# Performance work log

Hardware: AMD Instinct MI355X
Metric: run time of the kernel (lower is better)

Reference implementation:

```python
"""Two layers of a hybrid decoder trunk with parallel head groups (Hymba-style).

Each layer applies sandwich-normalised sub-layers:
  x = x + RMSNorm_post(W_out [mLSTM | sliding-window GQA with sinks | differential attention](RMSNorm_pre(x) W_in))
  x = x + RMSNorm_post(squared-ReLU MLP(RMSNorm_pre(x)))
One combined input projection W_in supplies the columns of all three head groups.
Every mixer is causal.

Input  x: (BATCH, SEQ, D_MODEL) float32
Output  : (BATCH, SEQ, D_MODEL)
"""
import math
import jax, jax.numpy as jnp
from jax import lax

D_MODEL = 1024
BATCH = 8
SEQ = 8192
DEPTH = 2

HEAD_DIM = 64
M_HEADS = 4
M_DIM = 64
CONV_WIDTH = 4
CHUNK = 128
S_HEADS = 8
S_KV_HEADS = 2
WINDOW = 128
D_HEADS = 4
D_QK = 32
D_V = 64
Q_BLOCK = 128
ROPE_THETA = 10000.0
D_FF = 4 * D_MODEL
EPS = 1e-6

M_WIDTH = M_HEADS * M_DIM
S_WIDTH = S_HEADS * HEAD_DIM
S_KV_WIDTH = S_KV_HEADS * HEAD_DIM
D_QK_WIDTH = D_HEADS * 2 * D_QK
D_WIDTH = D_HEADS * D_V
MIX_WIDTH = M_WIDTH + S_WIDTH + D_WIDTH
SPLIT_SIZES = (M_WIDTH, M_WIDTH, M_WIDTH, M_WIDTH, M_HEADS, M_HEADS,
               S_WIDTH, S_KV_WIDTH, S_KV_WIDTH,
               D_QK_WIDTH, D_QK_WIDTH, D_WIDTH)
IN_WIDTH = sum(SPLIT_SIZES)


def rms_norm(x, g):
    xf = x.astype(jnp.float32)
    y = xf * lax.rsqrt(jnp.mean(xf * xf, axis=-1, keepdims=True) + EPS)
    return (y * g.astype(jnp.float32)).astype(x.dtype)


def rope(x, pos):
    d = x.shape[-1]
    half = d // 2
    inv = ROPE_THETA ** (-jnp.arange(half, dtype=jnp.float32) * 2.0 / d)
    ang = pos.astype(jnp.float32)[:, None] * inv[None, :]
    cos = jnp.cos(ang)[None, :, None, :]
    sin = jnp.sin(ang)[None, :, None, :]
    xf = x.astype(jnp.float32)
    x1, x2 = xf[..., :half], xf[..., half:]
    return jnp.concatenate([x1 * cos - x2 * sin, x2 * cos + x1 * sin], axis=-1).astype(x.dtype)


def split_columns(z):
    parts = []
    start = 0
    for size in SPLIT_SIZES:
        parts.append(z[..., start:start + size])
        start += size
    return parts


def causal_conv(x, w, b):
    K = w.shape[0]
    S = x.shape[1]
    xp = jnp.pad(x, ((0, 0), (K - 1, 0), (0, 0)))
    y = xp[:, 0:S, :] * w[0]
    for j in range(1, K):
        y = y + xp[:, j:j + S, :] * w[j]
    return y + b


def mlstm_chunkwise(q, k, v, i_pre, f_pre):
    """Stabilised mLSTM, chunkwise-parallel. q,k,v: (B,S,H,D); i_pre,f_pre: (B,S,H).
    C_t = f_t C_{t-1} + i_t v_t k_t^T, n_t = f_t n_{t-1} + i_t k_t,
    h~_t = C_t q_t / max(|n_t . q_t|, 1), i_t = exp(i_pre), f_t = sigmoid(f_pre).
    Returns h~: (B,S,H,D) float32."""
    B, S, H, D = q.shape
    L = CHUNK
    nC = S // L
    qf = q.astype(jnp.float32)
    kf = k.astype(jnp.float32) * (D ** -0.5)
    vf = v.astype(jnp.float32)
    logf = jax.nn.log_sigmoid(f_pre.astype(jnp.float32))
    ig = i_pre.astype(jnp.float32)

    def to_chunks(a):
        a = a.reshape((B, nC, L, H) + a.shape[3:])
        return jnp.moveaxis(a, (1, 3), (0, 2))

    causal = jnp.tril(jnp.ones((L, L), dtype=bool))

    def step(carry, xs):
        C, n, m = carry
        qc, kc, vc, ic, fc = xs
        b = jnp.cumsum(fc, axis=-1)
        dmat = b[..., :, None] - b[..., None, :] + ic[..., None, :]
        dmat = jnp.where(causal, dmat, -jnp.inf)
        inter = b + m[..., None]
        m_t = jnp.maximum(inter, jnp.max(dmat, axis=-1))
        w_intra = jnp.exp(dmat - m_t[..., None])
        sc = jnp.einsum('bhtd,bhsd->bhts', qc, kc) * w_intra
        a_inter = jnp.exp(inter - m_t)
        num = (a_inter[..., None] * jnp.einsum('bhvk,bhtk->bhtv', C, qc)
               + jnp.einsum('bhts,bhsv->bhtv', sc, vc))
        den = a_inter * jnp.einsum('bhk,bhtk->bht', n, qc) + jnp.sum(sc, axis=-1)
        h = num / jnp.maximum(jnp.abs(den), jnp.exp(-m_t))[..., None]
        b_last = b[..., -1]
        g = b_last[..., None] - b + ic
        m_new = jnp.maximum(b_last + m, jnp.max(g, axis=-1))
        w_state = jnp.exp(g - m_new[..., None])
        decay = jnp.exp(b_last + m - m_new)
        C_new = decay[..., None, None] * C + jnp.einsum('bhs,bhsv,bhsk->bhvk', w_state, vc, kc)
        n_new = decay[..., None] * n + jnp.einsum('bhs,bhsk->bhk', w_state, kc)
        return (C_new, n_new, m_new), h

    init = (jnp.zeros((B, H, D, D), jnp.float32),
            jnp.zeros((B, H, D), jnp.float32),
            jnp.zeros((B, H), jnp.float32))
    xs = (to_chunks(qf), to_chunks(kf), to_chunks(vf), to_chunks(ig), to_chunks(logf))
    _, h = lax.scan(step, init, xs)
    return jnp.moveaxis(h, (0, 2), (1, 3)).reshape(B, S, H, D)


def sliding_window_gqa(q, k, v, sinks):
    """Causal sliding-window GQA with per-head sink logits, banded blocks of WINDOW queries.
    q: (B,S,Hq,D), k,v: (B,S,Hkv,D), sinks: (Hq,). Key j visible to query t iff 0 <= t-j < WINDOW."""
    B, S, Hq, D = q.shape
    Hkv = k.shape[2]
    G = Hq // Hkv
    W = WINDOW
    nB = S // W
    qb = q.reshape(B, nB, W, Hkv, G, D)

    def band(a):
        ab = a.reshape(B, nB, W, Hkv, D)
        prev = jnp.pad(ab, ((0, 0), (1, 0), (0, 0), (0, 0), (0, 0)))[:, :-1]
        return jnp.concatenate([prev, ab], axis=2)

    kb, vb = band(k), band(v)
    s = jnp.einsum('bnqhgd,bnkhd->bnhgqk', qb, kb).astype(jnp.float32) * (D ** -0.5)
    qpos = jnp.arange(W)[:, None] + W
    kpos = jnp.arange(2 * W)[None, :]
    rel = qpos - kpos
    valid = (rel >= 0) & (rel < W)
    valid = valid[None] & ((jnp.arange(nB)[:, None, None] > 0) | (kpos[None] >= W))
    s = jnp.where(valid[None, :, None, None], s, -jnp.inf)
    sink = sinks.astype(jnp.float32).reshape(Hkv, G)[None, None, :, :, None]
    mx = jnp.maximum(jnp.max(s, axis=-1), sink)
    e = jnp.exp(s - mx[..., None])
    denom = jnp.sum(e, axis=-1) + jnp.exp(sink - mx)
    p = e / denom[..., None]
    o = jnp.einsum('bnhgqk,bnkhd->bnqhgd', p.astype(v.dtype), vb)
    return o.reshape(B, S, Hq, D)


def differential_attention(q, k, v, lam):
    """Causal differential attention over 128-query blocks.
    q,k: (B,S,H,2,Dqk), v: (B,S,H,Dv), lam: scalar. out = (softmax(q1k1) - lam softmax(q2k2)) v."""
    B, S, H, _, Dk = q.shape
    nQ = S // Q_BLOCK
    qb = jnp.moveaxis(q.reshape(B, nQ, Q_BLOCK, H, 2, Dk), 1, 0)
    kpos = jnp.arange(S)

    def block(args):
        qblk, i = args
        s = jnp.einsum('bqhmd,bkhmd->bhmqk', qblk, k).astype(jnp.float32) * (Dk ** -0.5)
        qpos = i * Q_BLOCK + jnp.arange(Q_BLOCK)
        s = jnp.where(kpos[None, :] <= qpos[:, None], s, -jnp.inf)
        p = jax.nn.softmax(s, axis=-1)
        a = p[:, :, 0] - lam * p[:, :, 1]
        return jnp.einsum('bhqk,bkhd->bqhd', a.astype(v.dtype), v)

    o = lax.map(block, (qb, jnp.arange(nQ)))
    return jnp.moveaxis(o, 0, 1).reshape(B, S, H, v.shape[-1])


def hybrid_layer(x, layer_idx, w_in, conv_w, conv_b, i_bias, f_bias, m_norm_g, sinks,
                 lam_q1, lam_k1, lam_q2, lam_k2, sub_g, w_out, w_up, w_down,
                 g_pre_mix, g_post_mix, g_pre_mlp, g_post_mlp):
    B, S, _ = x.shape
    pos = jnp.arange(S)
    h = rms_norm(x, g_pre_mix)
    z = h @ w_in
    mq, mk, mv, mo, mi, mf, sq, sk, sv, dq, dk, dv = split_columns(z)

    qk = jax.nn.silu(causal_conv(jnp.concatenate([mq, mk], axis=-1), conv_w, conv_b))
    m_q = qk[..., :M_WIDTH].reshape(B, S, M_HEADS, M_DIM)
    m_k = qk[..., M_WIDTH:].reshape(B, S, M_HEADS, M_DIM)
    m_v = mv.reshape(B, S, M_HEADS, M_DIM)
    h_m = mlstm_chunkwise(m_q, m_k, m_v, mi + i_bias, mf + f_bias)
    h_m = rms_norm(h_m, m_norm_g.reshape(M_HEADS, M_DIM)).reshape(B, S, M_WIDTH)
    out_m = (jax.nn.sigmoid(mo.astype(jnp.float32)) * h_m).astype(x.dtype)

    s_q = rope(sq.reshape(B, S, S_HEADS, HEAD_DIM), pos)
    s_k = rope(sk.reshape(B, S, S_KV_HEADS, HEAD_DIM), pos)
    s_v = sv.reshape(B, S, S_KV_HEADS, HEAD_DIM)
    out_s = sliding_window_gqa(s_q, s_k, s_v, sinks).reshape(B, S, S_WIDTH)

    d_q = rope(dq.reshape(B, S, D_HEADS * 2, D_QK), pos).reshape(B, S, D_HEADS, 2, D_QK)
    d_k = rope(dk.reshape(B, S, D_HEADS * 2, D_QK), pos).reshape(B, S, D_HEADS, 2, D_QK)
    d_v = dv.reshape(B, S, D_HEADS, D_V)
    lam_init = 0.8 - 0.6 * math.exp(-0.3 * layer_idx)
    lam = (jnp.exp(jnp.sum(lam_q1.astype(jnp.float32) * lam_k1.astype(jnp.float32)))
           - jnp.exp(jnp.sum(lam_q2.astype(jnp.float32) * lam_k2.astype(jnp.float32)))
           + lam_init)
    o_d = differential_attention(d_q, d_k, d_v, lam)
    out_d = (rms_norm(o_d, sub_g) * (1.0 - lam_init)).reshape(B, S, D_WIDTH).astype(x.dtype)

    mix = jnp.concatenate([out_m, out_s.astype(x.dtype), out_d], axis=-1) @ w_out
    x = x + rms_norm(mix, g_post_mix)

    h2 = rms_norm(x, g_pre_mlp)
    u = jnp.square(jax.nn.relu(h2 @ w_up))
    x = x + rms_norm(u @ w_down, g_post_mlp)
    return x


def setup_inputs(seed: int = 0) -> dict:
    key = jax.random.key(seed)
    ks = jax.random.split(key, 21)
    f32 = jnp.float32

    def nrm(k, shape, scale):
        return jax.random.normal(k, shape, f32) * scale

    def gain(k, shape):
        return 1.0 + 0.02 * jax.random.normal(k, shape, f32)

    return {
        'x': jax.random.normal(ks[0], (BATCH, SEQ, D_MODEL), f32),
        'w_in': nrm(ks[1], (DEPTH, D_MODEL, IN_WIDTH), D_MODEL ** -0.5),
        'conv_w': nrm(ks[2], (DEPTH, CONV_WIDTH, 2 * M_WIDTH), CONV_WIDTH ** -0.5),
        'conv_b': nrm(ks[3], (DEPTH, 2 * M_WIDTH), 0.01),
        'i_bias': nrm(ks[4], (DEPTH, M_HEADS), 0.1),
        'f_bias': 3.0 + nrm(ks[5], (DEPTH, M_HEADS), 0.5),
        'm_norm_g': gain(ks[6], (DEPTH, M_WIDTH)),
        'sinks': nrm(ks[7], (DEPTH, S_HEADS), 0.5),
        'lam_q1': nrm(ks[8], (DEPTH, D_QK), 0.1),
        'lam_k1': nrm(ks[9], (DEPTH, D_QK), 0.1),
        'lam_q2': nrm(ks[10], (DEPTH, D_QK), 0.1),
        'lam_k2': nrm(ks[11], (DEPTH, D_QK), 0.1),
        'sub_g': gain(ks[12], (DEPTH, D_V)),
        'w_out': nrm(ks[13], (DEPTH, MIX_WIDTH, D_MODEL), MIX_WIDTH ** -0.5),
        'w_up': nrm(ks[14], (DEPTH, D_MODEL, D_FF), D_MODEL ** -0.5),
        'w_down': nrm(ks[15], (DEPTH, D_FF, D_MODEL), D_FF ** -0.5),
        'g_pre_mix': gain(ks[16], (DEPTH, D_MODEL)),
        'g_post_mix': gain(ks[17], (DEPTH, D_MODEL)),
        'g_pre_mlp': gain(ks[18], (DEPTH, D_MODEL)),
        'g_post_mlp': gain(ks[19], (DEPTH, D_MODEL)),
    }


def reference(x, w_in, conv_w, conv_b, i_bias, f_bias, m_norm_g, sinks,
              lam_q1, lam_k1, lam_q2, lam_k2, sub_g, w_out, w_up, w_down,
              g_pre_mix, g_post_mix, g_pre_mlp, g_post_mlp):
    for l in range(DEPTH):
        x = hybrid_layer(x, l, w_in[l], conv_w[l], conv_b[l], i_bias[l], f_bias[l],
                         m_norm_g[l], sinks[l], lam_q1[l], lam_k1[l], lam_q2[l], lam_k2[l],
                         sub_g[l], w_out[l], w_up[l], w_down[l],
                         g_pre_mix[l], g_post_mix[l], g_pre_mlp[l], g_post_mlp[l])
    return x
```

## Files before the change

kernel.hip:

```cpp
#include <hip/hip_runtime.h>
#include <hip/hip_cooperative_groups.h>
#include <cstdio>
#include <cstdint>
namespace cg = cooperative_groups;

#ifndef PH_MASK
#define PH_MASK 0x3ff
#endif
#ifndef REP_MASK
#define REP_MASK 0
#endif
#ifndef ONE_LAUNCH
#define ONE_LAUNCH 1
#endif

#define LAS __attribute__((address_space(3)))
typedef unsigned short bf16_t;
typedef short bf16x8 __attribute__((ext_vector_type(8)));
typedef short s16x4 __attribute__((ext_vector_type(4)));
typedef float f32x4 __attribute__((ext_vector_type(4)));
typedef float f32x2 __attribute__((ext_vector_type(2)));
typedef float f32x16 __attribute__((ext_vector_type(16)));
typedef unsigned u32x4 __attribute__((ext_vector_type(4)));
typedef unsigned u32x2 __attribute__((ext_vector_type(2)));
// ... 304 lines not shown
    f32x2* rope = (f32x2*)(ws_ + WS_ROPE);
    for (int e = blockIdx.x * NTHREADS + tid; e < SEQ * 32; e += G * NTHREADS) {
        const int pos = e >> 5, i = e & 31;
        const float inv = (float)exp(-(double)i * (9.210340371976184 / 32.0));
        const float ang = (float)pos * inv;
        float c, s; sincos_red((double)ang, c, s);
        rope[e] = (f32x2){c, s};
    }
    bf16_t* XB = (bf16_t*)(ws_ + WS_XB); float* RS = (float*)(ws_ + WS_RS);
    for (int m = gw; m < NTOK; m += NGW) row_to_bf16(P.in[0] + (size_t)m * DM, XB + (size_t)m * DM, RS + m, lane);
}

__device__ __forceinline__ void resid_pass(const Params& P, const float* gpost, bool last, int G) {
    const int tid = otid(), lane = tid & 63, wave = tid >> 6; unsigned char* const ws_ = optr(P.ws);
    const int gw = blockIdx.x * NWAVES + wave, NGW = G * NWAVES;
    const bf16_t* MIX = (const bf16_t*)(ws_ + WS_MIX); bf16_t* XB = (bf16_t*)(ws_ + WS_XB); float* RS = (float*)(ws_ + WS_RS);
    f32x4 gv[2][2];
#pragma unroll
    for (int j = 0; j < 2; ++j) { gv[j][0] = *(const f32x4*)(gpost + 512 * j + 8 * lane); gv[j][1] = *(const f32x4*)(gpost + 512 * j + 8 * lane + 4); }
    for (int m0 = gw; m0 < NTOK; m0 += 2 * NGW) {
        u32x4 mw[2][2], xw[2][2];
#pragma unroll
        for (int q = 0; q < 2; ++q) { const int m = m0 + q * NGW; if (m < NTOK) {
#pragma unroll
            for (int j = 0; j < 2; ++j) { mw[q][j] = *(const u32x4*)(MIX + (size_t)m * DM + 512 * j + 8 * lane); xw[q][j] = *(const u32x4*)(XB + (size_t)m * DM + 512 * j + 8 * lane); } } }
#pragma unroll
        for (int q = 0; q < 2; ++q) { const int m = m0 + q * NGW; if (m < NTOK) {
            f32x4 mv[2][2], bv[2][2]; float s = 0.f;
#pragma unroll
            for (int j = 0; j < 2; ++j) { const u32x4 w = mw[q][j], x = xw[q][j];
                mv[j][0] = (f32x4){bflo(w.x), bfhi(w.x), bflo(w.y), bfhi(w.y)}; mv[j][1] = (f32x4){bflo(w.z), bfhi(w.z), bflo(w.w), bfhi(w.w)};
                bv[j][0] = (f32x4){bflo(x.x), bfhi(x.x), bflo(x.y), bfhi(x.y)}; bv[j][1] = (f32x4){bflo(x.z), bfhi(x.z), bflo(x.w), bfhi(x.w)};
#pragma unroll
                for (int k = 0; k < 2; ++k) s += (mv[j][k].x * mv[j][k].x + mv[j][k].y * mv[j][k].y) + (mv[j][k].z * mv[j][k].z + mv[j][k].w * mv[j][k].w); }
            s = wave_sum(s);
            const float r = 1.f / sqrtf(s * (1.f / DM) + EPS);
            float s2 = 0.f;
#pragma unroll
            for (int j = 0; j < 2; ++j)
#pragma unroll
                for (int k = 0; k < 2; ++k) { bv[j][k] = bv[j][k] + mv[j][k] * r * gv[j][k]; s2 += (bv[j][k].x * bv[j][k].x + bv[j][k].y * bv[j][k].y) + (bv[j][k].z * bv[j][k].z + bv[j][k].w * bv[j][k].w); }
            if (last) {
#pragma unroll
                for (int j = 0; j < 2; ++j) { f32x4* o = (f32x4*)(P.out + (size_t)m * DM + 512 * j + 8 * lane); o[0] = bv[j][0]; o[1] = bv[j][1]; }
            } else {
                s2 = wave_sum(s2);
#pragma unroll
                for (int j = 0; j < 2; ++j) *(u32x4*)(XB + (size_t)m * DM + 512 * j + 8 * lane) = (u32x4){pk2(bv[j][0].x, bv[j][0].y), pk2(bv[j][0].z, bv[j][0].w), pk2(bv[j][1].x, bv[j][1].y), pk2(bv[j][1].z, bv[j][1].w)};
                if (lane == 0) RS[m] = 1.f / sqrtf(s2 * (1.f / DM) + EPS);
            }
        } }
    }
}

__device__ __forceinline__ void mlstm_gates(const bf16_t* Z, size_t t0, int hh, float ib, float fb, LAS float* bc, LAS float* ig, int tid) {
    if (tid < 64) {
        const int lane = tid;
        const bf16_t* g0 = Z + (t0 + 2 * lane) * ZP + ZC_G; const bf16_t* g1 = g0 + ZP;
        const float i0 = bf2f(g0[hh]) + ib, i1 = bf2f(g1[hh]) + ib;
        const float l0 = logsigmoidf_(bf2f(g0[4 + hh]) + fb), l1 = logsigmoidf_(bf2f(g1[4 + hh]) + fb);
        float x = l0 + l1;
#pragma unroll
        for (int o = 1; o < 64; o <<= 1) { const float t = __shfl_up(x, o); if (lane >= o) x += t; }
        bc[2 * lane] = x - l1; bc[2 * lane + 1] = x; ig[2 * lane] = i0; ig[2 * lane + 1] = i1;
    }
}
__device__ __forceinline__ void conv8(const bf16_t* zp, int tseq, const float* cw, const float* cb, int ch, float scale, float (&y)[8]) {
    const f32x4 b0 = *(const f32x4*)(cb + ch), b1 = *(const f32x4*)(cb + ch + 4);
    y[0] = b0[0]; y[1] = b0[1]; y[2] = b0[2]; y[3] = b0[3]; y[4] = b1[0]; y[5] = b1[1]; y[6] = b1[2]; y[7] = b1[3];
#pragma unroll
    for (int j = 0; j < 4; ++j) {
        if (tseq - 3 + j >= 0) {
            const u32x4 w = *(const u32x4*)(zp - (size_t)(3 - j) * ZP);
            const f32x4 c0 = *(const f32x4*)(cw + j * 512 + ch), c1 = *(const f32x4*)(cw + j * 512 + ch + 4);
            y[0] += bflo(w.x) * c0[0]; y[1] += bfhi(w.x) * c0[1]; y[2] += bflo(w.y) * c0[2]; y[3] += bfhi(w.y) * c0[3];
            y[4] += bflo(w.z) * c1[0]; y[5] += bfhi(w.z) * c1[1]; y[6] += bflo(w.w) * c1[2]; y[7] += bfhi(w.w) * c1[3];
        }
    }
#pragma unroll
    for (int i = 0; i < 8; ++i) y[i] = y[i] * sigmoidf_(y[i]) * scale;
}
constexpr int TS128 = 264;
constexpr int RS64 = 144;
__device__ __forceinline__ void mlstm_a_item(const Params& P, int l, int item, lds_t lds) {
    const int tid = otid(), lane = tid & 63, w = tid >> 6, r = lane & 31, h = lane >> 5; unsigned char* const ws_ = optr(P.ws);
    const int c = item & 63, hh = (item >> 6) & 3, b = item >> 8;
    const size_t t0 = (size_t)b * SEQ + (size_t)c * 128;
    const bf16_t* Z = (const bf16_t*)(ws_ + WS_ZB);
    const float* cw = P.in[2] + l * 4 * 512; const float* cb = P.in[3] + l * 512;
    lds_t KT = lds, VT = lds + 64 * TS128; LAS float* bc = (LAS float*)(lds + 2 * 64 * TS128); LAS float* ig = bc + 128; LAS float* wst = ig + 128;
    mlstm_gates(Z, t0, hh, P.in[4][l * 4 + hh], P.in[5][l * 4 + hh], bc, ig, tid);
    __syncthreads();
    const float blast = bc[127];
    if (tid < 128) wst[tid] = __expf(blast - bc[tid] + ig[tid]);
    __syncthreads();
#pragma unroll
    for (int q = 0; q < 2; ++q) {
        const int e = tid + q * 512, s = e >> 3, ch = e & 7;
        float y[8];
        conv8(Z + (t0 + s) * ZP + ZC_MK + hh * 64 + 8 * ch, c * 128 + s, cw, cb, 256 + hh * 64 + 8 * ch, 0.125f, y);
#pragma unroll
        for (int i = 0; i < 8; ++i) *(LAS bf16_t*)(KT + (8 * ch + i) * TS128 + s * 2) = f2bf(y[i]);
        const u32x4 vw = *(const u32x4*)(Z + (t0 + s) * ZP + ZC_MV + hh * 64 + 8 * ch);
        const float ws_ = wst[s];
        const float vv[8] = {bflo(vw.x), bfhi(vw.x), bflo(vw.y), bfhi(vw.y), bflo(vw.z), bfhi(vw.z), bflo(vw.w), bfhi(vw.w)};
#pragma unroll
        for (int i = 0; i < 8; ++i) *(LAS bf16_t*)(VT + (8 * ch + i) * TS128 + s * 2) = f2bf(vv[i] * ws_);
    }
    __syncthreads();
    float* DC = (float*)(ws_ + WS_DC) + (size_t)item * 4096; float* DN = (float*)(ws_ + WS_DN) + (size_t)item * 64; float* DEC = (float*)(ws_ + WS_DEC);
    if (w < 4) {
        const int vt = w >> 1, kt = w & 1;
        f32x16 acc = {};
#pragma unroll
        for (int ks = 0; ks < 8; ++ks) {
            const bf16x8 a = lds16(VT + (32 * vt + r) * TS128 + (16 * ks + 8 * h) * 2);
            const bf16x8 bb = lds16(KT + (32 * kt + r) * TS128 + (16 * ks + 8 * h) * 2);
            acc = MFMA32(a, bb, acc);
        }
#pragma unroll
        for (int i = 0; i < 16; ++i) DC[(32 * vt + crow(i, h)) * 64 + 32 * kt + r] = acc[i];
    } else if (w == 4) {
        float sum = 0.f;
#pragma unroll 4
        for (int s8 = 0; s8 < 16; ++s8) {
            const u32x4 kw = *(const LAS u32x4*)(KT + lane * TS128 + s8 * 16);
            const f32x4 w0 = *(const LAS f32x4*)(wst + 8 * s8), w1 = *(const LAS f32x4*)(wst + 8 * s8 + 4);
            sum += bflo(kw.x) * w0[0] + bfhi(kw.x) * w0[1] + bflo(kw.y) * w0[2] + bfhi(kw.y) * w0[3] + bflo(kw.z) * w1[0] + bfhi(kw.z) * w1[1] + bflo(kw.w) * w1[2] + bfhi(kw.w) * w1[3];
        }
        DN[lane] = sum;
    } else if (w == 5 && lane == 0) DEC[item] = __expf(blast);
    __syncthreads();
}
__device__ __forceinline__ void mlstm_scan(const Params& P, int G) {
    unsigned char* const ws_ = optr(P.ws); const int tid = otid();
    const float* DC = (const float*)(ws_ + WS_DC); const float* DN = (const float*)(ws_ + WS_DN); const float* DEC = (const float*)(ws_ + WS_DEC);
    bf16_t* CS = (bf16_t*)(ws_ + WS_CS); float* NS = (float*)(ws_ + WS_NS);
    for (int ch = blockIdx.x * NTHREADS + tid; ch < 32 * 4160; ch += G * NTHREADS) {
        const int seq = ch / 4160, e = ch % 4160;
        const bool isc = e < 4096; const int k = e - 4096;
        float st = 0.f;
        for (int c0 = 0; c0 < 64; c0 += 16) {
            float dv[16], de[16];
#pragma unroll
            for (int j = 0; j < 16; ++j) { const int it = seq * 64 + c0 + j; de[j] = DEC[it]; dv[j] = isc ? DC[(size_t)it * 4096 + e] : DN[it * 64 + k]; }
#pragma unroll
            for (int j = 0; j < 16; ++j) { const int it = seq * 64 + c0 + j; if (isc) CS[(size_t)it * 4096 + e] = f2bf(st); else NS[it * 64 + k] = st; st = de[j] * st + dv[j]; }
        }
    }
}
__device__ __forceinline__ void mlstm_c_item(const Params& P, int l, int item, lds_t lds) {
    const int tid = otid(), lane = tid & 63, w = tid >> 6, r = lane & 31, h = lane >> 5; unsigned char* const ws_ = optr(P.ws);
    const int c = item & 63, hh = (item >> 6) & 3, b = item >> 8;
    const size_t t0 = (size_t)b * SEQ + (size_t)c * 128;
    const bf16_t* Z = (const bf16_t*)(ws_ + WS_ZB);
    const float* cw = P.in[2] + l * 4 * 512; const float* cb = P.in[3] + l * 512;
    lds_t Qs = lds, Ks = Qs + 128 * RS64, VT = Ks + 128 * RS64, Cs = VT + 64 * TS128, Hs = Cs + 64 * RS64;
    LAS float* bc = (LAS float*)(Hs + 128 * RS64); LAS float* ig = bc + 128; LAS float* ns = ig + 128;
    mlstm_gates(Z, t0, hh, P.in[4][l * 4 + hh], P.in[5][l * 4 + hh], bc, ig, tid);
#pragma unroll
    for (int q = 0; q < 2; ++q) {
        const int e = tid + q * 512, s = e >> 3, ch = e & 7;
        float y[8];
        conv8(Z + (t0 + s) * ZP + ZC_MQ + hh * 64 + 8 * ch, c * 128 + s, cw, cb, hh * 64 + 8 * ch, 1.f, y);
        *(LAS u32x4*)(Qs + s * RS64 + ch * 16) = (u32x4){pk2(y[0], y[1]), pk2(y[2], y[3]), pk2(y[4], y[5]), pk2(y[6], y[7])};
        conv8(Z + (t0 + s) * ZP + ZC_MK + hh * 64 + 8 * ch, c * 128 + s, cw, cb, 256 + hh * 64 + 8 * ch, 0.125f, y);
        *(LAS u32x4*)(Ks + s * RS64 + ch * 16) = (u32x4){pk2(y[0], y[1]), pk2(y[2], y[3]), pk2(y[4], y[5]), pk2(y[6], y[7])};
        const u32x4 vw = *(const u32x4*)(Z + (t0 + s) * ZP + ZC_MV + hh * 64 + 8 * ch);
        const unsigned vv[4] = {vw.x, vw.y, vw.z, vw.w};
#pragma unroll
        for (int i = 0; i < 4; ++i) { *(LAS bf16_t*)(VT + (8 * ch + 2 * i) * TS128 + s * 2) = (bf16_t)(vv[i] & 0xffffu); *(LAS bf16_t*)(VT + (8 * ch + 2 * i + 1) * TS128 + s * 2) = (bf16_t)(vv[i] >> 16); }
    }
    { const int v = tid >> 3, ch = tid & 7; *(LAS u32x4*)(Cs + v * RS64 + ch * 16) = *(const u32x4*)((const bf16_t*)(ws_ + WS_CS) + (size_t)item * 4096 + v * 64 + ch * 8); }
    if (tid < 64) ns[tid] = ((const float*)(ws_ + WS_NS))[item * 64 + tid];
    __syncthreads();
    if (w < 4) {
        const int tt = w, tl = 32 * tt + r;
        bf16x8 qf[4];
#pragma unroll
        for (int ks = 0; ks < 4; ++ks) qf[ks] = lds16(Qs + tl * RS64 + (16 * ks + 8 * h) * 2);
        f32x16 num[2] = {};
#pragma unroll
        for (int vt = 0; vt < 2; ++vt)
#pragma unroll
            for (int ks = 0; ks < 4; ++ks) num[vt] = MFMA32(lds16(Cs + (32 * vt + r) * RS64 + (16 * ks + 8 * h) * 2), qf[ks], num[vt]);
        float nq = 0.f;
#pragma unroll
        for (int ks = 0; ks < 4; ++ks) {
            const u32x4 qw = __builtin_bit_cast(u32x4, qf[ks]);
            const f32x4 n0 = *(const LAS f32x4*)(ns + 16 * ks + 8 * h), n1 = *(const LAS f32x4*)(ns + 16 * ks + 8 * h + 4);
            nq += bflo(qw.x) * n0[0] + bfhi(qw.x) * n0[1] + bflo(qw.y) * n0[2] + bfhi(qw.y) * n0[3] + bflo(qw.z) * n1[0] + bfhi(qw.z) * n1[1] + bflo(qw.w) * n1[2] + bfhi(qw.w) * n1[3];
        }
        nq = swap_add(nq);
        const float bt = bc[tl], eb = __expf(bt);
#pragma unroll
        for (int vt = 0; vt < 2; ++vt)
#pragma unroll
            for (int i = 0; i < 16; ++i) num[vt][i] *= eb;
        float den = 0.f;
        for (int st = 0; st <= tt; ++st) {
            f32x16 S = {};
#pragma unroll
            for (int ks = 0; ks < 4; ++ks) S = MFMA32(lds16(Ks + (32 * st + r) * RS64 + (16 * ks + 8 * h) * 2), qf[ks], S);
#pragma unroll
            for (int i = 0; i < 16; ++i) { const int s = 32 * st + crow(i, h); const float wgt = (s <= tl) ? __expf(bt - bc[s] + ig[s]) : 0.f; S[i] *= wgt; den += S[i]; }
#pragma unroll
            for (int s2 = 0; s2 < 2; ++s2) { const bf16x8 pf = pack8(S, s2);
#pragma unroll
                for (int vt = 0; vt < 2; ++vt) { lds_t vp = VT + (32 * vt + r) * TS128 + (32 * st + 16 * s2 + 4 * h) * 2; num[vt] = MFMA32(lds8x2(vp, vp + 16), pf, num[vt]); } }
        }
        den = swap_add(den) + eb * nq;
        const float dinv = 1.f / fmaxf(fabsf(den), 1.f);
        float ss = 0.f;
#pragma unroll
        for (int vt = 0; vt < 2; ++vt)
#pragma unroll
            for (int i = 0; i < 16; ++i) { num[vt][i] *= dinv; ss += num[vt][i] * num[vt][i]; }
        ss = swap_add(ss);
        const float rn = 1.f / sqrtf(ss * (1.f / 64.f) + EPS);
#pragma unroll
        for (int vt = 0; vt < 2; ++vt)
#pragma unroll
            for (int i = 0; i < 16; ++i) *(LAS bf16_t*)(Hs + tl * RS64 + (32 * vt + crow(i, h)) * 2) = f2bf(num[vt][i] * rn);
    }
    __syncthreads();
    bf16_t* CAT = (bf16_t*)(ws_ + WS_CAT);
    const float* mg = P.in[6] + l * 256 + hh * 64;
#pragma unroll
    for (int q = 0; q < 2; ++q) {
        const int e = tid + q * 512, t = e >> 3, ch = e & 7;
        const u32x4 hw = *(const LAS u32x4*)(Hs + t * RS64 + ch * 16);
        const u32x4 ow = *(const u32x4*)(Z + (t0 + t) * ZP + ZC_MO + hh * 64 + 8 * ch);
        const f32x4 g0 = *(const f32x4*)(mg + 8 * ch), g1 = *(const f32x4*)(mg + 8 * ch + 4);
        u32x4 o;
        o.x = pk2(bflo(hw.x) * g0[0] * sigmoidf_(bflo(ow.x)), bfhi(hw.x) * g0[1] * sigmoidf_(bfhi(ow.x)));
        o.y = pk2(bflo(hw.y) * g0[2] * sigmoidf_(bflo(ow.y)), bfhi(hw.y) * g0[3] * sigmoidf_(bfhi(ow.y)));
        o.z = pk2(bflo(hw.z) * g1[0] * sigmoidf_(bflo(ow.z)), bfhi(hw.z) * g1[1] * sigmoidf_(bfhi(ow.z)));
        o.w = pk2(bflo(hw.w) * g1[2] * sigmoidf_(bflo(ow.w)), bfhi(hw.w) * g1[3] * sigmoidf_(bfhi(ow.w)));
        *(u32x4*)(CAT + (t0 + t) * DM + hh * 64 + 8 * ch) = o;
    }
    __syncthreads();
}

constexpr int TS256 = 520;
__device__ __forceinline__ void swa_item(const Params& P, int l, int item, lds_t lds) {
    const int tid = otid(), lane = tid & 63, w = tid >> 6, r = lane & 31, h = lane >> 5; unsigned char* const ws_ = optr(P.ws);
    const int kvh = item & 1, nb = (item >> 1) & 63, b = item >> 7;
    const size_t t0 = (size_t)b * SEQ + (size_t)nb * 128;
    const bf16_t* Z = (const bf16_t*)(ws_ + WS_ZB);
    lds_t Ks = lds, VT = lds + 256 * RS64, Os = VT + 64 * TS256;
#pragma unroll
    for (int q = 0; q < 4; ++q) {
        const int e = tid + q * 512, kb = e >> 3, ch = e & 7;
        u32x4 kw = {0u, 0u, 0u, 0u}, vw = {0u, 0u, 0u, 0u};
        if (nb > 0 || kb >= 128) { const bf16_t* zr = Z + (t0 - 128 + kb) * ZP; kw = *(const u32x4*)(zr + ZC_SK + kvh * 64 + 8 * ch); vw = *(const u32x4*)(zr + ZC_SV + kvh * 64 + 8 * ch); }
        *(LAS u32x4*)(Ks + kb * RS64 + ch * 16) = kw;
        const unsigned vv[4] = {vw.x, vw.y, vw.z, vw.w};
#pragma unroll
        for (int i = 0; i < 4; ++i) { *(LAS bf16_t*)(VT + (8 * ch + 2 * i) * TS256 + kb * 2) = (bf16_t)(vv[i] & 0xffffu); *(LAS bf16_t*)(VT + (8 * ch + 2 * i + 1) * TS256 + kb * 2) = (bf16_t)(vv[i] >> 16); }
    }
    __syncthreads();
    bf16_t* CAT = (bf16_t*)(ws_ + WS_CAT);
    lds_t Ow = Os + w * 32 * RS64;
    for (int cc = w; cc < 16; cc += 8) {
        const int hq = cc >> 2, qt = cc & 3, hg = kvh * 4 + hq, ql = 32 * qt + r;
        const float sink = P.in[7][l * 8 + hg];
        const bf16_t* qp = Z + (t0 + ql) * ZP + ZC_SQ + hg * 64;
        bf16x8 qf[4];
#pragma unroll
        for (int ks = 0; ks < 4; ++ks) qf[ks] = *(const bf16x8*)(qp + 16 * ks + 8 * h);
        f32x16 S[5];
        float mx = sink;
#pragma unroll
        for (int k5 = 0; k5 < 5; ++k5) {
            const int kt = qt + k5;
            S[k5] = (f32x16){};
#pragma unroll
            for (int ks = 0; ks < 4; ++ks) S[k5] = MFMA32(lds16(Ks + (32 * kt + r) * RS64 + (16 * ks + 8 * h) * 2), qf[ks], S[k5]);
#pragma unroll
            for (int i = 0; i < 16; ++i) { const int kb = 32 * kt + crow(i, h); const bool ok = (kb > ql) && (kb <= ql + 128) && (nb > 0 || kb >= 128);
                S[k5][i] = ok ? S[k5][i] * 0.125f : -1e30f; mx = fmaxf(mx, S[k5][i]); }
        }
        mx = swap_max(mx);
        float sum = 0.f;
#pragma unroll
        for (int k5 = 0; k5 < 5; ++k5)
#pragma unroll
            for (int i = 0; i < 16; ++i) { S[k5][i] = __expf(S[k5][i] - mx); sum += S[k5][i]; }
        sum = swap_add(sum) + __expf(sink - mx);
        const float inv = 1.f / sum;
        f32x16 O[2] = {};
#pragma unroll
        for (int k5 = 0; k5 < 5; ++k5) {
            const int kt = qt + k5;
#pragma unroll
            for (int i = 0; i < 16; ++i) S[k5][i] *= inv;
#pragma unroll
            for (int s2 = 0; s2 < 2; ++s2) { const bf16x8 pf = pack8(S[k5], s2);
#pragma unroll
                for (int dt = 0; dt < 2; ++dt) { lds_t vp = VT + (32 * dt + r) * TS256 + (32 * kt + 16 * s2 + 4 * h) * 2; O[dt] = MFMA32(lds8x2(vp, vp + 16), pf, O[dt]); } }
        }
#pragma unroll
        for (int dt = 0; dt < 2; ++dt)
#pragma unroll
            for (int i = 0; i < 16; ++i) *(LAS bf16_t*)(Ow + r * RS64 + (32 * dt + crow(i, h)) * 2) = f2bf(O[dt][i]);
        asm volatile("s_waitcnt lgkmcnt(0)" ::: "memory");
#pragma unroll
        for (int it = 0; it < 4; ++it) { const int row = it * 8 + (lane >> 3), ch = lane & 7; const u32x4 v = *(const LAS u32x4*)(Ow + row * RS64 + ch * 16);
            *(u32x4*)(CAT + (t0 + 32 * qt + row) * DM + 256 + hg * 64 + 8 * ch) = v; }
        asm volatile("s_waitcnt lgkmcnt(0)" ::: "memory");
    }
    __syncthreads();
}

typedef short v4i16_t __attribute__((ext_vector_type(4)));
__device__ __forceinline__ s16x4 vtr(lds_t p) { return __builtin_bit_cast(s16x4, __builtin_amdgcn_ds_read_tr16_b64_v4i16((LAS v4i16_t*)p)); }
constexpr int DKS = 144, DVS = 192;
constexpr int DK_BYTES = 64 * DKS, DV_BYTES = 64 * DVS, DBUF = DK_BYTES + DV_BYTES;
__device__ __forceinline__ void dsoftmax(f32x16& S0, f32x16& S1, unsigned& qxw, f32x16& Oa, f32x16& Ob, float& mx, float& ls, bf16x8 (&pf)[2][2], bool first, bool needmask, int kbase, int qrow, int h) {
    if (needmask) {
#pragma unroll
// ... 50 lines not shown
    const int koff = r * DKS + 16 * h, voff = DK_BYTES + (((lane & 15) >> 2) + 4 * h) * DVS + (16 * ((lane >> 4) & 1) + 4 * (lane & 3)) * 2;
    u32x4 kreg = *(const u32x4*)kg, vreg = *(const u32x4*)vg;
    *(LAS u32x4*)(lds + soffk) = kreg; *(LAS u32x4*)(lds + soffv) = vreg;
    kreg = *(const u32x4*)(kg + (size_t)64 * ZP); vreg = *(const u32x4*)(vg + (size_t)64 * ZP);
    __syncthreads();
    f32x16 S0a, S0b, S1a, S1b;
    bf16x8 pf0[2][2], pf1[2][2];
    dqk(S0a, S0b, qxw[0], lds + koff, qf[0], h);
    int bc = 0, bn = DBUF;
    for (int t = 0; t < NT; ++t) {
        const bool act = t < Tw, needmask = (64 * t + 63 > wmin);
        lds_t Tb = lds + bc, Tn = lds + bn;
        SBAR();
        if (act) {
            dqk(S1a, S1b, qxw[1], Tb + koff + 64, qf[1], h);
            dsoftmax(S0a, S0b, qxw[0], O[0][0], O[0][1], mx[0], ls[0], pf0, t == 0, needmask, 64 * t, qrow, h);
        }
        SBAR();
        if (t + 1 < NT) { *(LAS u32x4*)(Tn + soffk) = kreg; *(LAS u32x4*)(Tn + soffv) = vreg; }
        __syncthreads();
        if (t + 2 < NT) { kreg = *(const u32x4*)(kg + (size_t)(t + 2) * 64 * ZP); vreg = *(const u32x4*)(vg + (size_t)(t + 2) * 64 * ZP); }
        SBAR();
        if (act) {
            if (t + 1 < Tw) dqk(S0a, S0b, qxw[0], Tn + koff, qf[0], h);
            dsoftmax(S1a, S1b, qxw[1], O[1][0], O[1][1], mx[1], ls[1], pf1, t == 0, needmask, 64 * t, qrow, h);
            SBAR();
#pragma unroll
            for (int kh = 0; kh < 2; ++kh)
#pragma unroll
                for (int s2 = 0; s2 < 2; ++s2) {
                    bf16x8 vf[2];
#pragma unroll
                    for (int dt = 0; dt < 2; ++dt) { lds_t vp = Tb + voff + (32 * kh + 16 * s2) * DVS + 64 * dt; const s16x4 lo = vtr(vp), hi = vtr(vp + 8 * DVS); vf[dt] = __builtin_shufflevector(lo, hi, 0, 1, 2, 3, 4, 5, 6, 7); }
                    O[0][0] = MFMA32(vf[0], pf0[kh][s2], O[0][0]); O[0][1] = MFMA32(vf[1], pf0[kh][s2], O[0][1]);
                    O[1][0] = MFMA32(vf[0], pf1[kh][s2], O[1][0]); O[1][1] = MFMA32(vf[1], pf1[kh][s2], O[1][1]);
                }
        }
        bc = bn; bn = (bn == 2 * DBUF) ? 0 : bn + DBUF;
    }
    const float i1 = 1.f / swap_add(ls[0]), i2 = lam / swap_add(ls[1]);
    float ss = 0.f;
#pragma unroll
    for (int dt = 0; dt < 2; ++dt)
#pragma unroll
        for (int i = 0; i < 16; ++i) { const float o = O[0][dt][i] * i1 - O[1][dt][i] * i2; O[0][dt][i] = o; ss += o * o; }
    ss = swap_add(ss);
    const float rn = oscale / sqrtf(ss * (1.f / 64.f) + EPS);
    lds_t Ow = Os + w * 32 * RS64;
#pragma unroll
    for (int dt = 0; dt < 2; ++dt)
#pragma unroll
        for (int i = 0; i < 16; ++i) *(LAS bf16_t*)(Ow + r * RS64 + (32 * dt + crow(i, h)) * 2) = f2bf(O[0][dt][i] * rn);
    asm volatile("s_waitcnt lgkmcnt(0)" ::: "memory");
    bf16_t* CAT = (bf16_t*)(ws_ + WS_CAT);
    const float* sg = P.in[12] + l * 64;
#pragma unroll
    for (int it = 0; it < 4; ++it) { const int row = it * 8 + (lane >> 3), ch = lane & 7; const u32x4 v = *(const LAS u32x4*)(Ow + row * RS64 + ch * 16);
        const f32x4 g0 = *(const f32x4*)(sg + 8 * ch), g1 = *(const f32x4*)(sg + 8 * ch + 4);
        u32x4 o; o.x = pk2(bflo(v.x) * g0[0], bfhi(v.x) * g0[1]); o.y = pk2(bflo(v.y) * g0[2], bfhi(v.y) * g0[3]); o.z = pk2(bflo(v.z) * g1[0], bfhi(v.z) * g1[1]); o.w = pk2(bflo(v.w) * g1[2], bfhi(v.w) * g1[3]);
        *(u32x4*)(CAT + (row0 + wmin + row) * DM + 768 + hd * 64 + 8 * ch) = o; }
    __syncthreads();
}
#undef SBAR

constexpr int N_PHASES = 19;
__global__ void __launch_bounds__(NTHREADS, 2) hybrid_fwd(Params P) {
    extern __shared__ __attribute__((aligned(16))) unsigned char lds_raw[];
    lds_t lds = (lds_t)lds_raw;
    cg::grid_group grid = cg::this_grid();
    const int G = gridDim.x, lo = P.ph_lo, hi = P.ph_hi;
    int ph = 0;
#define PHASE_BEGIN(k) if (((PH_MASK >> (k)) & 1) && lo <= ph && ph < hi) { for (int rep_ = 0; rep_ <= ((REP_MASK >> (k)) & 1); ++rep_) { if (rep_) grid.sync();
#define PHASE_END   } if (ph + 1 < hi) grid.sync(); } ++ph;
    PHASE_BEGIN(0) prologue(P, lds, G); PHASE_END
    for (int l = 0; l < 2; ++l) {
        unsigned char* wb = P.ws + WS_W + (size_t)l * W_LAYER;
        bf16_t* XB = (bf16_t*)(P.ws + WS_XB); float* RS = (float*)(P.ws + WS_RS);
        PHASE_BEGIN(1) {
            pg8::Gemm g{XB, (const bf16_t*)(wb + W_IN), NTOK, ZP, DM}; pg8::StaticOrder S; S.init(NTOK, ZP, G, (int)blockIdx.x);
            pg8::EpiInProj E{(bf16_t*)(P.ws + WS_ZB), RS, (const f32x2*)(P.ws + WS_ROPE)};
            pg8::gemm_phase<pg8::EpiInProj, pg8::StaticOrder, true, true>(lds, g, S, E);
        } PHASE_END
        PHASE_BEGIN(2) {
            for (int it = blockIdx.x; it < 2048; it += G) mlstm_a_item(P, l, it, lds);
            for (int it = blockIdx.x; it < 1024; it += G) swa_item(P, l, it, lds);
        } PHASE_END
        PHASE_BEGIN(3) {
            mlstm_scan(P, G);
            float d1 = 0.f, d2 = 0.f;
            for (int i = 0; i < 32; ++i) { d1 += P.in[8][l * 32 + i] * P.in[9][l * 32 + i]; d2 += P.in[10][l * 32 + i] * P.in[11][l * 32 + i]; }
            const float lam_init = 0.8f - 0.6f * expf(-0.3f * (float)l);
            const float lam = expf(d1) - expf(d2) + lam_init;
            for (int vg = blockIdx.x; vg < 256; vg += G) {
                const int seq = vg >> 3, j = vg & 7;
                diff_item(P, l, seq, 31 - j, lds, lam, 1.f - lam_init);
                diff_item(P, l, seq, 16 + j, lds, lam, 1.f - lam_init);
                diff_item(P, l, seq, 15 - j, lds, lam, 1.f - lam_init);
                diff_item(P, l, seq, j, lds, lam, 1.f - lam_init);
            }
        } PHASE_END
        PHASE_BEGIN(4) {
            for (int it = blockIdx.x; it < 2048; it += G) mlstm_c_item(P, l, it, lds);
        } PHASE_END
        PHASE_BEGIN(5) {
            pg8::Gemm g{(const bf16_t*)(P.ws + WS_CAT), (const bf16_t*)(wb + W_OUT), NTOK, DM, DM}; pg8::StaticOrder S; S.init(NTOK, DM, G, (int)blockIdx.x);
            pg8::EpiRow<0> E{(bf16_t*)(P.ws + WS_MIX), DM, nullptr};
            pg8::gemm_phase<pg8::EpiRow<0>, pg8::StaticOrder, true, true>(lds, g, S, E);
        } PHASE_END
        PHASE_BEGIN(6) resid_pass(P, P.in[17] + l * DM, false, G); PHASE_END
        PHASE_BEGIN(7) {
            pg8::Gemm g{XB, (const bf16_t*)(wb + W_UP), NTOK, FF, DM}; pg8::StaticOrder S; S.init(NTOK, FF, G, (int)blockIdx.x);
            pg8::EpiRow<1> E{(bf16_t*)(P.ws + WS_U), FF, RS};
            pg8::gemm_phase<pg8::EpiRow<1>, pg8::StaticOrder, true, true>(lds, g, S, E);
        } PHASE_END
        PHASE_BEGIN(8) {
            pg8::Gemm g{(const bf16_t*)(P.ws + WS_U), (const bf16_t*)(wb + W_DOWN), NTOK, DM, FF}; pg8::StaticOrder S; S.init(NTOK, DM, G, (int)blockIdx.x);
            pg8::EpiRow<0> E{(bf16_t*)(P.ws + WS_MIX), DM, nullptr};
            pg8::gemm_phase<pg8::EpiRow<0>, pg8::StaticOrder, true, true>(lds, g, S, E);
        } PHASE_END
        PHASE_BEGIN(9) resid_pass(P, P.in[19] + l * DM, l == 1, G); PHASE_END
    }
#undef PHASE_BEGIN
#undef PHASE_END
}

extern "C" void kernel_launch(void* const* d_in, const int* in_sizes, int n_in, void* d_out, int out_size, void* d_ws, size_t ws_size, hipStream_t stream) {
    static int grid = 0;
    if (grid == 0) {
        if (n_in != 20 || out_size != NTOK * DM || ws_size < WS_END) { fprintf(stderr, "kernel_launch: unexpected shapes (n_in %d out %d ws %zu)\n", n_in, out_size, ws_size); grid = -1; return; }
        int dev = 0, cus = 0, per_cu = 0;
        hipGetDevice(&dev); hipDeviceGetAttribute(&cus, hipDeviceAttributeMultiprocessorCount, dev);
        if (hipFuncSetAttribute((const void*)hybrid_fwd, hipFuncAttributeMaxDynamicSharedMemorySize, LDS_BYTES) != hipSuccess) { fprintf(stderr, "kernel_launch: hipFuncSetAttribute failed\n"); grid = -1; return; }
        if (hipOccupancyMaxActiveBlocksPerMultiprocessor(&per_cu, (const void*)hybrid_fwd, NTHREADS, LDS_BYTES) != hipSuccess || per_cu < 1) { fprintf(stderr, "kernel_launch: occupancy query says %d\n", per_cu); per_cu = 1; }
        (void)hipGetLastError();
        grid = cus;
    }
    if (grid < 0) return;
    Params p{};
    for (int i = 0; i < 20; ++i) p.in[i] = (const float*)d_in[i];
    p.out = (float*)d_out; p.ws = (unsigned char*)d_ws;
#if ONE_LAUNCH
    p.ph_lo = 0; p.ph_hi = N_PHASES;
    void* args[] = {&p};
    hipError_t e = hipLaunchCooperativeKernel((const void*)hybrid_fwd, dim3(grid), dim3(NTHREADS), args, LDS_BYTES, stream);
    if (e != hipSuccess) fprintf(stderr, "cooperative launch failed: %s (grid %d)\n", hipGetErrorString(e), grid);
#else
    for (int ph = 0; ph < N_PHASES; ++ph) {
        p.ph_lo = ph; p.ph_hi = ph + 1;
        hipLaunchKernelGGL(hybrid_fwd, dim3(grid), dim3(NTHREADS), LDS_BYTES, stream, p);
    }
#endif
}
```

Before: 5.624 ms.

## Process two mLSTM chunk items per block, splitting waves into halves

The mLSTM chunk-state and output phases now have each 512-thread block handle two chunk items at once. Each 256-thread half works on its own LDS region, so all 8 waves do MFMA work instead of only 4 while the others sat idle. The key-sum reduction is split across the four waves of each half and combined through LDS. In the output phase the H buffer now reuses the Q buffer, which lowers per-item LDS use so two items fit. The cost is more LDS per block, which may limit occupancy, plus an extra barrier pair for the reduction.

```diff
diff --git a/kernel.hip b/kernel.hip
--- a/kernel.hip
+++ b/kernel.hip
@@ -410,35 +410,38 @@
 }
 constexpr int TS128 = 264;
 constexpr int RS64 = 144;
-__device__ __forceinline__ void mlstm_a_item(const Params& P, int l, int item, lds_t lds) {
+constexpr int MA_LDS = 2 * 64 * TS128 + 3 * 128 * 4;
+__device__ __forceinline__ void mlstm_a_pair(const Params& P, int l, int pair, lds_t lds0) {
     const int tid = otid(), lane = tid & 63, w = tid >> 6, r = lane & 31, h = lane >> 5; unsigned char* const ws_ = optr(P.ws);
+    const int half = w >> 2, hw = w & 3, ht = tid & 255, item = 2 * pair + half;
+    lds_t lds = lds0 + half * MA_LDS;
     const int c = item & 63, hh = (item >> 6) & 3, b = item >> 8;
     const size_t t0 = (size_t)b * SEQ + (size_t)c * 128;
     const bf16_t* Z = (const bf16_t*)(ws_ + WS_ZB);
     const float* cw = P.in[2] + l * 4 * 512; const float* cb = P.in[3] + l * 512;
     lds_t KT = lds, VT = lds + 64 * TS128; LAS float* bc = (LAS float*)(lds + 2 * 64 * TS128); LAS float* ig = bc + 128; LAS float* wst = ig + 128;
-    mlstm_gates(Z, t0, hh, P.in[4][l * 4 + hh], P.in[5][l * 4 + hh], bc, ig, tid);
+    mlstm_gates(Z, t0, hh, P.in[4][l * 4 + hh], P.in[5][l * 4 + hh], bc, ig, ht);
     __syncthreads();
     const float blast = bc[127];
-    if (tid < 128) wst[tid] = __expf(blast - bc[tid] + ig[tid]);
-    __syncthreads();
-#pragma unroll
-    for (int q = 0; q < 2; ++q) {
-        const int e = tid + q * 512, s = e >> 3, ch = e & 7;
+    if (ht < 128) wst[ht] = __expf(blast - bc[ht] + ig[ht]);
+    __syncthreads();
+#pragma unroll
+    for (int q = 0; q < 4; ++q) {
+        const int e = ht + q * 256, s = e >> 3, ch = e & 7;
         float y[8];
         conv8(Z + (t0 + s) * ZP + ZC_MK + hh * 64 + 8 * ch, c * 128 + s, cw, cb, 256 + hh * 64 + 8 * ch, 0.125f, y);
 #pragma unroll
         for (int i = 0; i < 8; ++i) *(LAS bf16_t*)(KT + (8 * ch + i) * TS128 + s * 2) = f2bf(y[i]);
         const u32x4 vw = *(const u32x4*)(Z + (t0 + s) * ZP + ZC_MV + hh * 64 + 8 * ch);
-        const float ws_ = wst[s];
+        const float ws2 = wst[s];
         const float vv[8] = {bflo(vw.x), bfhi(vw.x), bflo(vw.y), bfhi(vw.y), bflo(vw.z), bfhi(vw.z), bflo(vw.w), bfhi(vw.w)};
 #pragma unroll
-        for (int i = 0; i < 8; ++i) *(LAS bf16_t*)(VT + (8 * ch + i) * TS128 + s * 2) = f2bf(vv[i] * ws_);
+        for (int i = 0; i < 8; ++i) *(LAS bf16_t*)(VT + (8 * ch + i) * TS128 + s * 2) = f2bf(vv[i] * ws2);
     }
     __syncthreads();
     float* DC = (float*)(ws_ + WS_DC) + (size_t)item * 4096; float* DN = (float*)(ws_ + WS_DN) + (size_t)item * 64; float* DEC = (float*)(ws_ + WS_DEC);
-    if (w < 4) {
-        const int vt = w >> 1, kt = w & 1;
+    {
+        const int vt = hw >> 1, kt = hw & 1;
         f32x16 acc = {};
 #pragma unroll
         for (int ks = 0; ks < 8; ++ks) {
@@ -448,16 +451,21 @@
         }
 #pragma unroll
         for (int i = 0; i < 16; ++i) DC[(32 * vt + crow(i, h)) * 64 + 32 * kt + r] = acc[i];
-    } else if (w == 4) {
+    }
+    {
         float sum = 0.f;
-#pragma unroll 4
-        for (int s8 = 0; s8 < 16; ++s8) {
-            const u32x4 kw = *(const LAS u32x4*)(KT + lane * TS128 + s8 * 16);
-            const f32x4 w0 = *(const LAS f32x4*)(wst + 8 * s8), w1 = *(const LAS f32x4*)(wst + 8 * s8 + 4);
+#pragma unroll
+        for (int s8 = 0; s8 < 4; ++s8) {
+            const u32x4 kw = *(const LAS u32x4*)(KT + lane * TS128 + (4 * hw + s8) * 16);
+            const f32x4 w0 = *(const LAS f32x4*)(wst + 8 * (4 * hw + s8)), w1 = *(const LAS f32x4*)(wst + 8 * (4 * hw + s8) + 4);
             sum += bflo(kw.x) * w0[0] + bfhi(kw.x) * w0[1] + bflo(kw.y) * w0[2] + bfhi(kw.y) * w0[3] + bflo(kw.z) * w1[0] + bfhi(kw.z) * w1[1] + bflo(kw.w) * w1[2] + bfhi(kw.w) * w1[3];
         }
-        DN[lane] = sum;
-    } else if (w == 5 && lane == 0) DEC[item] = __expf(blast);
+        __syncthreads();
+        bc[hw * 64 + lane] = sum;
+        __syncthreads();
+        if (hw == 0) DN[lane] = (bc[lane] + bc[64 + lane]) + (bc[128 + lane] + bc[192 + lane]);
+        if (hw == 1 && lane == 0) DEC[item] = __expf(blast);
+    }
     __syncthreads();
 }
 __device__ __forceinline__ void mlstm_scan(const Params& P, int G) {
@@ -477,18 +485,21 @@
         }
     }
 }
-__device__ __forceinline__ void mlstm_c_item(const Params& P, int l, int item, lds_t lds) {
+constexpr int MC_LDS = 2 * 128 * RS64 + 64 * TS128 + 64 * RS64 + 3 * 128 * 4;
+__device__ __forceinline__ void mlstm_c_pair(const Params& P, int l, int pair, lds_t lds0) {
     const int tid = otid(), lane = tid & 63, w = tid >> 6, r = lane & 31, h = lane >> 5; unsigned char* const ws_ = optr(P.ws);
+    const int half = w >> 2, hw = w & 3, ht = tid & 255, item = 2 * pair + half;
+    lds_t lds = lds0 + half * MC_LDS;
     const int c = item & 63, hh = (item >> 6) & 3, b = item >> 8;
     const size_t t0 = (size_t)b * SEQ + (size_t)c * 128;
     const bf16_t* Z = (const bf16_t*)(ws_ + WS_ZB);
     const float* cw = P.in[2] + l * 4 * 512; const float* cb = P.in[3] + l * 512;
-    lds_t Qs = lds, Ks = Qs + 128 * RS64, VT = Ks + 128 * RS64, Cs = VT + 64 * TS128, Hs = Cs + 64 * RS64;
-    LAS float* bc = (LAS float*)(Hs + 128 * RS64); LAS float* ig = bc + 128; LAS float* ns = ig + 128;
-    mlstm_gates(Z, t0, hh, P.in[4][l * 4 + hh], P.in[5][l * 4 + hh], bc, ig, tid);
-#pragma unroll
-    for (int q = 0; q < 2; ++q) {
-        const int e = tid + q * 512, s = e >> 3, ch = e & 7;
+    lds_t Qs = lds, Ks = Qs + 128 * RS64, VT = Ks + 128 * RS64, Cs = VT + 64 * TS128, Hs = Qs;
+    LAS float* bc = (LAS float*)(Cs + 64 * RS64); LAS float* ig = bc + 128; LAS float* ns = ig + 128;
+    mlstm_gates(Z, t0, hh, P.in[4][l * 4 + hh], P.in[5][l * 4 + hh], bc, ig, ht);
+#pragma unroll
+    for (int q = 0; q < 4; ++q) {
+        const int e = ht + q * 256, s = e >> 3, ch = e & 7;
         float y[8];
         conv8(Z + (t0 + s) * ZP + ZC_MQ + hh * 64 + 8 * ch, c * 128 + s, cw, cb, hh * 64 + 8 * ch, 1.f, y);
         *(LAS u32x4*)(Qs + s * RS64 + ch * 16) = (u32x4){pk2(y[0], y[1]), pk2(y[2], y[3]), pk2(y[4], y[5]), pk2(y[6], y[7])};
@@ -499,11 +510,12 @@
 #pragma unroll
         for (int i = 0; i < 4; ++i) { *(LAS bf16_t*)(VT + (8 * ch + 2 * i) * TS128 + s * 2) = (bf16_t)(vv[i] & 0xffffu); *(LAS bf16_t*)(VT + (8 * ch + 2 * i + 1) * TS128 + s * 2) = (bf16_t)(vv[i] >> 16); }
     }
-    { const int v = tid >> 3, ch = tid & 7; *(LAS u32x4*)(Cs + v * RS64 + ch * 16) = *(const u32x4*)((const bf16_t*)(ws_ + WS_CS) + (size_t)item * 4096 + v * 64 + ch * 8); }
-    if (tid < 64) ns[tid] = ((const float*)(ws_ + WS_NS))[item * 64 + tid];
-    __syncthreads();
-    if (w < 4) {
-        const int tt = w, tl = 32 * tt + r;
+#pragma unroll
+    for (int q = 0; q < 2; ++q) { const int e = ht + q * 256, v = e >> 3, ch = e & 7; *(LAS u32x4*)(Cs + v * RS64 + ch * 16) = *(const u32x4*)((const bf16_t*)(ws_ + WS_CS) + (size_t)item * 4096 + v * 64 + ch * 8); }
+    if (ht < 64) ns[ht] = ((const float*)(ws_ + WS_NS))[item * 64 + ht];
+    __syncthreads();
+    {
+        const int tt = hw, tl = 32 * tt + r;
         bf16x8 qf[4];
 #pragma unroll
         for (int ks = 0; ks < 4; ++ks) qf[ks] = lds16(Qs + tl * RS64 + (16 * ks + 8 * h) * 2);
@@ -531,7 +543,7 @@
 #pragma unroll
             for (int ks = 0; ks < 4; ++ks) S = MFMA32(lds16(Ks + (32 * st + r) * RS64 + (16 * ks + 8 * h) * 2), qf[ks], S);
 #pragma unroll
-            for (int i = 0; i < 16; ++i) { const int s = 32 * st + crow(i, h); const float wgt = (s <= tl) ? __expf(bt - bc[s] + ig[s]) : 0.f; S[i] *= wgt; den += S[i]; }
+            for (int i = 0; i < 16; ++i) { const int s2 = 32 * st + crow(i, h); const float wgt = (s2 <= tl) ? __expf(bt - bc[s2] + ig[s2]) : 0.f; S[i] *= wgt; den += S[i]; }
 #pragma unroll
             for (int s2 = 0; s2 < 2; ++s2) { const bf16x8 pf = pack8(S, s2);
 #pragma unroll
@@ -555,16 +567,16 @@
     bf16_t* CAT = (bf16_t*)(ws_ + WS_CAT);
     const float* mg = P.in[6] + l * 256 + hh * 64;
 #pragma unroll
-    for (int q = 0; q < 2; ++q) {
-        const int e = tid + q * 512, t = e >> 3, ch = e & 7;
-        const u32x4 hw = *(const LAS u32x4*)(Hs + t * RS64 + ch * 16);
+    for (int q = 0; q < 4; ++q) {
+        const int e = ht + q * 256, t = e >> 3, ch = e & 7;
+        const u32x4 hw4 = *(const LAS u32x4*)(Hs + t * RS64 + ch * 16);
         const u32x4 ow = *(const u32x4*)(Z + (t0 + t) * ZP + ZC_MO + hh * 64 + 8 * ch);
         const f32x4 g0 = *(const f32x4*)(mg + 8 * ch), g1 = *(const f32x4*)(mg + 8 * ch + 4);
         u32x4 o;
-        o.x = pk2(bflo(hw.x) * g0[0] * sigmoidf_(bflo(ow.x)), bfhi(hw.x) * g0[1] * sigmoidf_(bfhi(ow.x)));
-        o.y = pk2(bflo(hw.y) * g0[2] * sigmoidf_(bflo(ow.y)), bfhi(hw.y) * g0[3] * sigmoidf_(bfhi(ow.y)));
-        o.z = pk2(bflo(hw.z) * g1[0] * sigmoidf_(bflo(ow.z)), bfhi(hw.z) * g1[1] * sigmoidf_(bfhi(ow.z)));
-        o.w = pk2(bflo(hw.w) * g1[2] * sigmoidf_(bflo(ow.w)), bfhi(hw.w) * g1[3] * sigmoidf_(bfhi(ow.w)));
+        o.x = pk2(bflo(hw4.x) * g0[0] * sigmoidf_(bflo(ow.x)), bfhi(hw4.x) * g0[1] * sigmoidf_(bfhi(ow.x)));
+        o.y = pk2(bflo(hw4.y) * g0[2] * sigmoidf_(bflo(ow.y)), bfhi(hw4.y) * g0[3] * sigmoidf_(bfhi(ow.y)));
+        o.z = pk2(bflo(hw4.z) * g1[0] * sigmoidf_(bflo(ow.z)), bfhi(hw4.z) * g1[1] * sigmoidf_(bfhi(ow.z)));
+        o.w = pk2(bflo(hw4.w) * g1[2] * sigmoidf_(bflo(ow.w)), bfhi(hw4.w) * g1[3] * sigmoidf_(bfhi(ow.w)));
         *(u32x4*)(CAT + (t0 + t) * DM + hh * 64 + 8 * ch) = o;
     }
     __syncthreads();
@@ -781,7 +793,7 @@
             pg8::gemm_phase<pg8::EpiInProj, pg8::StaticOrder, true, true>(lds, g, S, E);
         } PHASE_END
         PHASE_BEGIN(2) {
-            for (int it = blockIdx.x; it < 2048; it += G) mlstm_a_item(P, l, it, lds);
+            for (int it = blockIdx.x; it < 1024; it += G) mlstm_a_pair(P, l, it, lds);
             for (int it = blockIdx.x; it < 1024; it += G) swa_item(P, l, it, lds);
         } PHASE_END
         PHASE_BEGIN(3) {
@@ -799,7 +811,7 @@
             }
         } PHASE_END
         PHASE_BEGIN(4) {
-            for (int it = blockIdx.x; it < 2048; it += G) mlstm_c_item(P, l, it, lds);
+            for (int it = blockIdx.x; it < 1024; it += G) mlstm_c_pair(P, l, it, lds);
         } PHASE_END
         PHASE_BEGIN(5) {
             pg8::Gemm g{(const bf16_t*)(P.ws + WS_CAT), (const bf16_t*)(wb + W_OUT), NTOK, DM, DM}; pg8::StaticOrder S; S.init(NTOK, DM, G, (int)blockIdx.x);
```

Measured after the change: 5.511 ms. 2.0% less time.
